# Performance work log

Hardware: AMD Instinct MI355X
Metric: run time of the kernel (lower is better)

The kernel has to match this reference:

```python
import math
import jax, jax.numpy as jnp
from jax import lax
import numpy as np

D_MODEL = 2048
BATCH = 16
SEQ = 256
DEPTH = 4
DEC_BATCH = 4
DEC_SEQ = 1024
PAST_LEN = 256

GRID_W = 64
MLA_HEADS = 8
MLA_NOPE = 128
MLA_ROPE = 64
MLA_V = 128
Q_LORA = 512
KV_LORA = 256
MLA_WIDTH = MLA_HEADS * MLA_V
FNET_GROUPS = 4
FNET_GROUP_DIM = 128
FNET_WIDTH = FNET_GROUPS * FNET_GROUP_DIM
RWKV_HEADS = 8
RWKV_HEAD_DIM = 64
RWKV_WIDTH = RWKV_HEADS * RWKV_HEAD_DIM
W_LORA = 64
A_LORA = 64
G_LORA = 128
MIX_WIDTH = MLA_WIDTH + FNET_WIDTH + RWKV_WIDTH
IN_SIZES = (Q_LORA, KV_LORA, MLA_ROPE, FNET_WIDTH, 3 * RWKV_WIDTH, W_LORA, A_LORA, G_LORA)
IN_WIDTH = Q_LORA + KV_LORA + MLA_ROPE + FNET_WIDTH + 3 * RWKV_WIDTH + W_LORA + A_LORA + G_LORA
D_FF = 5632
CONV_W = 3
QUERY_BLOCK = 128
ROPE_BASE = 10000.0
EPS = 1e-6
GN_EPS = 64e-5
DECAY_SCALE = math.exp(-0.5)


def _split(x, sizes):
    idx = np.cumsum(sizes)[:-1].tolist()
    return jnp.split(x, idx, axis=-1)


def rmsnorm(x, g):
    x32 = x.astype(jnp.float32)
    y = x32 * lax.rsqrt(jnp.mean(x32 * x32, axis=-1, keepdims=True) + EPS)
    return (y * g.astype(jnp.float32)).astype(x.dtype)


def dwconv3(x, w):
    xp = jnp.pad(x, ((0, 0), (1, 1), (0, 0)))
    return xp[:, :-2] * w[0] + xp[:, 1:-1] * w[1] + xp[:, 2:] * w[2]


def rope_tables(T, dtype):
    rows = T // GRID_W
    t = jnp.arange(rows * GRID_W)
    row = (t // GRID_W).astype(jnp.float32)
    col = (t % GRID_W).astype(jnp.float32)
    n = MLA_ROPE // 4
    inv = ROPE_BASE ** (-jnp.arange(n, dtype=jnp.float32) / n)
    ang = jnp.concatenate([row[:, None] * inv, col[:, None] * inv], axis=-1)
    return jnp.cos(ang).astype(dtype), jnp.sin(ang).astype(dtype)


def apply_rope(x, cos, sin):
    half = MLA_ROPE // 2
    x1, x2 = x[..., :half], x[..., half:]
    return jnp.concatenate([x1 * cos - x2 * sin, x1 * sin + x2 * cos], axis=-1)


def up_kv(c_kv, w_ukv):
    B, T, _ = c_kv.shape
    kv = (c_kv @ w_ukv).reshape(B, T, MLA_HEADS, MLA_NOPE + MLA_V)
    return kv[..., :MLA_NOPE], kv[..., MLA_NOPE:]


def block_attention(q_nope, q_rope, k_nope, k_rope, v):
    B, Tq, H, _ = q_nope.shape
    nb = Tq // QUERY_BLOCK
    scale = (MLA_NOPE + MLA_ROPE) ** -0.5

    def one_block(qs):
        qn, qr = qs
        s = jnp.einsum('bqhd,bkhd->bhqk', qn, k_nope) + jnp.einsum('bqhd,bkd->bhqk', qr, k_rope)
        p = jax.nn.softmax(s.astype(jnp.float32) * scale, axis=-1).astype(v.dtype)
        return jnp.einsum('bhqk,bkhd->bqhd', p, v)

    qn = q_nope.reshape(B, nb, QUERY_BLOCK, H, MLA_NOPE).swapaxes(0, 1)
    qr = q_rope.reshape(B, nb, QUERY_BLOCK, H, MLA_ROPE).swapaxes(0, 1)
    out = lax.map(one_block, (qn, qr))
    return out.swapaxes(0, 1).reshape(B, Tq, H * MLA_V)


def fourier_mix(xf):
    B, T, _ = xf.shape
    z = xf.astype(jnp.float32).reshape(B, T, FNET_GROUPS, FNET_GROUP_DIM)
    out = jnp.fft.fft2(z, axes=(1, 3), norm='ortho').real
    return out.reshape(B, T, FNET_WIDTH).astype(xf.dtype)


def rwkv_scan(r, w, kt, v, kh, a, s0):
    def step(S, inp):
        r_t, w_t, k_t, v_t, kh_t, a_t = inp
        sk = jnp.einsum('bhvk,bhk->bhv', S, kh_t)
        S = (S * w_t[:, :, None, :] - sk[..., None] * (a_t * kh_t)[:, :, None, :]
             + v_t[..., None] * k_t[:, :, None, :])
        return S, jnp.einsum('bhvk,bhk->bhv', S, r_t)

    xs = tuple(jnp.moveaxis(t, 1, 0) for t in (r, w, kt, v, kh, a))
    S, ys = lax.scan(step, s0, xs)
    return jnp.moveaxis(ys, 0, 1), S


def rwkv_mix(rkv, w_lo, a_lo, g_lo, p, s0_f, s0_b):
    B, T, _ = rkv.shape
    f32 = jnp.float32
    r, k, v = jnp.split(dwconv3(rkv, p['rwkv_conv']).astype(f32), 3, axis=-1)
    w_lo, a_lo, g_lo = w_lo.astype(f32), a_lo.astype(f32), g_lo.astype(f32)
    w = jnp.exp(-DECAY_SCALE * jax.nn.sigmoid(
        p['rwkv_w0'][:, None, None, :] + jnp.einsum('btr,drc->dbtc', jnp.tanh(w_lo), p['rwkv_w2'])))
    a = jax.nn.sigmoid(p['rwkv_a0'][:, None, None, :] + jnp.einsum('btr,drc->dbtc', a_lo, p['rwkv_a2']))
    g = jax.nn.sigmoid(g_lo) @ p['rwkv_g2']

    def heads(t):
        return t.reshape(t.shape[:-1] + (RWKV_HEADS, RWKV_HEAD_DIM))

    kappa = heads(k * p['rwkv_k_k'])
    kh = kappa * lax.rsqrt(jnp.sum(kappa * kappa, axis=-1, keepdims=True) + EPS)
    kt = heads(k * (1.0 + (a - 1.0) * p['rwkv_k_a']))
    rh, vh, wh, ah = heads(r), heads(v), heads(w), heads(a)
    y_f, S_f = rwkv_scan(rh, wh[0], kt[0], vh, kh, ah[0], s0_f.astype(f32))

    def flip(t):
        return t[:, ::-1]

    y_b, S_b = rwkv_scan(flip(rh), flip(wh[1]), flip(kt[1]), flip(vh), flip(kh), flip(ah[1]),
                         s0_b.astype(f32))
    y = y_f + flip(y_b)
    mu = jnp.mean(y, axis=-1, keepdims=True)
    var = jnp.mean((y - mu) ** 2, axis=-1, keepdims=True)
    yn = ((y - mu) * lax.rsqrt(var + GN_EPS)).reshape(B, T, RWKV_WIDTH) * p['rwkv_gn_g'] + p['rwkv_gn_b']
    bonus = jnp.sum(rh[None] * kt * heads(p['rwkv_r_k']), axis=-1, keepdims=True).sum(0) * vh
    out = (yn + bonus.reshape(B, T, RWKV_WIDTH)) * g
    return out.astype(rkv.dtype), S_f, S_b


def mixers(h, p, ctx, rope):
    B, T, _ = h.shape
    q_dn, kv_dn, k_rope, xf, rkv, w_lo, a_lo, g_lo = _split(h @ p['w_in'], IN_SIZES)
    q = (rmsnorm(q_dn, p['g_q_norm']) @ p['w_uq']).reshape(B, T, MLA_HEADS, MLA_NOPE + MLA_ROPE)
    q_nope, q_rope = q[..., :MLA_NOPE], q[..., MLA_NOPE:]
    c_kv = rmsnorm(kv_dn, p['g_kv_norm'])
    k_nope, v = up_kv(c_kv, p['w_ukv'])
    if ctx is None:
        k_nope_all, k_rope_all, v_all = k_nope, k_rope, v
        s0_f = jnp.zeros((B, RWKV_HEADS, RWKV_HEAD_DIM, RWKV_HEAD_DIM), jnp.float32)
        s0_b = s0_f
    else:
        ctx_ckv, ctx_krope, s0_f, s0_b = ctx
        cos, sin = rope
        q_rope = apply_rope(q_rope, cos[:, None], sin[:, None])
        k_rope_lat = apply_rope(k_rope, cos, sin)
        ck_nope, cv = up_kv(ctx_ckv.astype(h.dtype), p['w_ukv'])
        k_nope_all = jnp.concatenate([ck_nope, k_nope], axis=1)
        k_rope_all = jnp.concatenate([ctx_krope.astype(h.dtype), k_rope_lat], axis=1)
        v_all = jnp.concatenate([cv, v], axis=1)
    attn = block_attention(q_nope, q_rope, k_nope_all, k_rope_all, v_all)
    four = fourier_mix(xf)
    rw, S_f, S_b = rwkv_mix(rkv, w_lo, a_lo, g_lo, p, s0_f, s0_b)
    mix = jnp.concatenate([attn, four, rw], axis=-1)
    return mix, (c_kv, k_rope, S_f, S_b)


def conv_ffn(h, p):
    u = dwconv3(h @ p['ffn_w_up'], p['ffn_conv']) + p['ffn_conv_b']
    gate, val = jnp.split(u, 2, axis=-1)
    return (jax.nn.silu(gate) * val) @ p['ffn_w_down']


def trunk_layer(x, mod, p, ctx, rope):
    sh1, sc1, g1, sh2, sc2, g2 = jnp.split(mod[:, None, :].astype(x.dtype), 6, axis=-1)
    h = rmsnorm(x, p['g_pre_mix']) * (1.0 + sc1) + sh1
    mix, side = mixers(h, p, ctx, rope)
    x = x + g1 * rmsnorm(mix @ p['w_out'], p['g_post_mix'])
    h = rmsnorm(x, p['g_pre_ffn']) * (1.0 + sc2) + sh2
    x = x + g2 * rmsnorm(conv_ffn(h, p), p['g_post_ffn'])
    return x, side


def setup_inputs(seed: int = 0) -> dict:
    key = jax.random.key(seed)
    ks = jax.random.split(key, 40)

    def nrm(i, shape, scale):
        return jax.random.normal(ks[i], shape, jnp.float32) * scale

    L = DEPTH
    R = RWKV_WIDTH
    return {
        'x_prompt': nrm(0, (BATCH, SEQ, D_MODEL), 1.0),
        'x_sample': nrm(1, (DEC_BATCH, DEC_SEQ, D_MODEL), 1.0),
        'cache_mla_ckv': nrm(2, (DEC_BATCH, L, PAST_LEN, KV_LORA), 1.0),
        'cache_mla_krope': nrm(3, (DEC_BATCH, L, PAST_LEN, MLA_ROPE), 1.0),
        'state_rwkv': nrm(4, (DEC_BATCH, L, 2, RWKV_HEADS, RWKV_HEAD_DIM, RWKV_HEAD_DIM), 0.1),
        'c': nrm(5, (DEC_BATCH, D_MODEL), 1.0),
        'c_ctx': nrm(6, (D_MODEL,), 1.0),
        'w_mod': nrm(7, (L, D_MODEL, 6 * D_MODEL), 0.5 * D_MODEL ** -0.5),
        'b_mod': nrm(8, (L, 6 * D_MODEL), 0.01),
        'g_pre_mix': 1.0 + nrm(9, (L, D_MODEL), 0.05),
        'g_post_mix': 1.0 + nrm(10, (L, D_MODEL), 0.05),
        'g_pre_ffn': 1.0 + nrm(11, (L, D_MODEL), 0.05),
        'g_post_ffn': 1.0 + nrm(12, (L, D_MODEL), 0.05),
        'w_in': nrm(13, (L, D_MODEL, IN_WIDTH), D_MODEL ** -0.5),
        'g_q_norm': 1.0 + nrm(14, (L, Q_LORA), 0.05),
        'w_uq': nrm(15, (L, Q_LORA, MLA_HEADS * (MLA_NOPE + MLA_ROPE)), Q_LORA ** -0.5),
        'g_kv_norm': 1.0 + nrm(16, (L, KV_LORA), 0.05),
        'w_ukv': nrm(17, (L, KV_LORA, MLA_HEADS * (MLA_NOPE + MLA_V)), KV_LORA ** -0.5),
        'rwkv_conv': nrm(18, (L, CONV_W, 3 * R), CONV_W ** -0.5),
        'rwkv_w0': nrm(19, (L, 2, R), 1.0),
        'rwkv_w2': nrm(20, (L, 2, W_LORA, R), 0.5 * W_LORA ** -0.5),
        'rwkv_a0': nrm(21, (L, 2, R), 0.5),
        'rwkv_a2': nrm(22, (L, 2, A_LORA, R), 0.5 * A_LORA ** -0.5),
        'rwkv_g2': nrm(23, (L, G_LORA, R), G_LORA ** -0.5),
        'rwkv_k_k': 0.85 + nrm(24, (L, R), 0.05),
        'rwkv_k_a': 1.0 + nrm(25, (L, R), 0.05),
        'rwkv_r_k': nrm(26, (L, R), 0.1),
        'rwkv_gn_g': 1.0 + nrm(27, (L, R), 0.05),
        'rwkv_gn_b': nrm(28, (L, R), 0.01),
        'w_out': nrm(29, (L, MIX_WIDTH, D_MODEL), MIX_WIDTH ** -0.5),
        'ffn_w_up': nrm(30, (L, D_MODEL, 2 * D_FF), D_MODEL ** -0.5),
        'ffn_conv': nrm(31, (L, CONV_W, 2 * D_FF), CONV_W ** -0.5),
        'ffn_conv_b': nrm(32, (L, 2 * D_FF), 0.01),
        'ffn_w_down': nrm(33, (L, D_FF, D_MODEL), D_FF ** -0.5),
    }


def reference(x_prompt, x_sample, cache_mla_ckv, cache_mla_krope, state_rwkv, c, c_ctx,
              w_mod, b_mod, g_pre_mix, g_post_mix, g_pre_ffn, g_post_ffn,
              w_in, g_q_norm, w_uq, g_kv_norm, w_ukv,
              rwkv_conv, rwkv_w0, rwkv_w2, rwkv_a0, rwkv_a2, rwkv_g2,
              rwkv_k_k, rwkv_k_a, rwkv_r_k, rwkv_gn_g, rwkv_gn_b,
              w_out, ffn_w_up, ffn_conv, ffn_conv_b, ffn_w_down):
# ... rest of the reference not shown
```

## Files before the change

kernel.hip:

```cpp
#include <hip/hip_runtime.h>
#include <cstdio>
#include <cstdint>
namespace pg8 {
#define PG8_LAS __attribute__((address_space(3)))
typedef unsigned short bf16_t;
typedef short bf16x8 __attribute__((ext_vector_type(8)));
typedef float f32x4 __attribute__((ext_vector_type(4)));
typedef unsigned u32x4 __attribute__((ext_vector_type(4)));
constexpr int BM = 256, BK = 64, HALF = 128, HTB = HALF * BK * 2  , STAGE_BYTES = 8 * HTB, NXCD = 8, WGM = 8;

__host__ __device__ __forceinline__ int lds_byte(int r, int c) { const int st = (r >> 4) * 2 + (c >> 5), rr = r & 15, cc = c & 31, ob = rr * 64 + cc * 2; return st * 1024 + (ob ^ (((ob >> 9) & 1) << 5)); }
__host__ __device__ __forceinline__ void stage_rc(int b, int& R, int& C) { const int st = b / 1024, sb = b % 1024, swz = sb ^ (((sb >> 9) & 1) << 5); R = (st >> 1) * 16 + swz / 64; C = (st & 1) * 32 + (swz % 64) / 2; }
__host__ __device__ __forceinline__ int perm32(int rho) { const int n = rho >> 4, i = rho & 15; return 8 * (i >> 2) + 4 * n + (i & 3); }

struct Unit { int pm, pn; };
struct Gemm { const bf16_t* A; const bf16_t* Bt; int M, N, K, lda; };

struct StaticOrder {
    int nM, nN, nwg, G, c;
    __host__ __device__ void init(int M, int N, int G_, int c_) { nM = M / BM; nN = N / BM; nwg = nM * nN; G = G_; c = c_; }
    __host__ __device__ bool next(int i, Unit& u) const {
        const long L = (long)i * G + c; if (L >= nwg) return false;
        int wgid = (int)L; { const int q = nwg / NXCD, r = nwg % NXCD, xcd = wgid % NXCD, off = wgid / NXCD; wgid = (xcd < r ? xcd * (q + 1) : r * (q + 1) + (xcd - r) * q) + off; }
        const int nig = WGM * nN, gid = wgid / nig, fm = gid * WGM, gsz = (nM - fm) < WGM ? (nM - fm) : WGM;
// ... 323 lines not shown
}
__device__ __forceinline__ float sigmoidf_(float x) { return 1.0f / (1.0f + __expf(-x)); }
#define XB_TMO      128
#define XB_XCNT(j)  (256  + 64 * (j))
#define XB_XSUB(j)  (1280 + 64 * (j))
#define XB_XGEN(j)  (2304 + 64 * (j))
#define XB_TOP      3328
#define XB_TOPGEN   3392
#define XCD_BAR_WORDS 3456
#define XB_SPIN_CAP (1u << 18)

__device__ __forceinline__ unsigned xb_ld(unsigned* p)              { return __hip_atomic_load(p, __ATOMIC_RELAXED, __HIP_MEMORY_SCOPE_AGENT); }
__device__ __forceinline__ unsigned xb_add(unsigned* p, unsigned v) { return __hip_atomic_fetch_add(p, v, __ATOMIC_RELAXED, __HIP_MEMORY_SCOPE_AGENT); }
__device__ __forceinline__ unsigned xb_xcc_id() { return (unsigned)__builtin_amdgcn_s_getreg((3 << 11) | 20) & 0xFu; }
#define XB_SPIN(cond, bar) do { unsigned _sp = 0; while (cond) { __builtin_amdgcn_s_sleep(1); \
    if ((++_sp & 255u) == 0u) { if (xb_ld(&(bar)[XB_TMO])) break; if (_sp > XB_SPIN_CAP) { atomicAdd(&(bar)[XB_TMO], 1u); break; } } } } while (0)

struct XcdBarrier {
    unsigned* bar; unsigned x;
    volatile LAS unsigned* st;
};

__device__ __forceinline__ XcdBarrier xcd_barrier_post(unsigned* bar, volatile LAS unsigned* st) {
    XcdBarrier b; b.bar = bar; b.x = xb_xcc_id(); b.st = st;
    if (threadIdx.x == 0) (void)xb_add(&bar[XB_XCNT(b.x)], 1u);
    return b;
}
__device__ __forceinline__ void xcd_barrier_complete(unsigned* bar, unsigned x, unsigned& nloc, unsigned& nx) {
    const unsigned G = gridDim.x * gridDim.y * gridDim.z;
    unsigned sum, cnt, mine, sp = 0u;
    for (;;) {
        sum = 0u; cnt = 0u; mine = 0u;
#pragma unroll
        for (unsigned j = 0; j < 16; ++j) { const unsigned c = xb_ld(&bar[XB_XCNT(j)]); sum += c; cnt += (c > 0u) ? 1u : 0u; mine = (j == x) ? c : mine; }
        if (sum == G) break;
        __builtin_amdgcn_s_sleep(1);
        if ((++sp & 255u) == 0u) { if (xb_ld(&bar[XB_TMO])) break; if (sp > XB_SPIN_CAP) { atomicAdd(&bar[XB_TMO], 1u); break; } }
    }
    nloc = mine > 0u ? mine : 1u; nx = cnt > 0u ? cnt : 1u;
}

__device__ __forceinline__ void xcd_barrier(const XcdBarrier& b) {
    asm volatile("s_waitcnt vmcnt(0)" ::: "memory");
    __syncthreads();
    if (threadIdx.x == 0) {
        unsigned* bar = b.bar;
        __builtin_amdgcn_s_waitcnt(0);
        unsigned nloc = b.st[0], nx = b.st[1];
        if (nloc == 0u) { xcd_barrier_complete(bar, b.x, nloc, nx); b.st[0] = nloc; b.st[1] = nx; }
        const unsigned old = xb_add(&bar[XB_XSUB(b.x)], 1u);
        const unsigned gen = old / nloc;
        if (old + 1u == (gen + 1u) * nloc) {
            __builtin_amdgcn_fence(__ATOMIC_RELEASE, "agent");
            asm volatile("s_waitcnt vmcnt(0)" ::: "memory");
            const unsigned og = xb_add(&bar[XB_TOP], 1u);
            const unsigned tg = og / nx;
            if (og + 1u == (tg + 1u) * nx) xb_add(&bar[XB_TOPGEN], 1u);
            else XB_SPIN(xb_ld(&bar[XB_TOPGEN]) == tg, bar);
            __builtin_amdgcn_fence(__ATOMIC_ACQUIRE, "agent");
            xb_add(&bar[XB_XGEN(b.x)], 1u);
            asm volatile("s_waitcnt vmcnt(0)" ::: "memory");
        } else {
            XB_SPIN(xb_ld(&bar[XB_XGEN(b.x)]) == gen, bar);
            __builtin_amdgcn_fence(__ATOMIC_ACQUIRE, "agent");
            asm volatile("s_waitcnt vmcnt(0)" ::: "memory");
        }
    }
    __syncthreads();
}

struct Frame {
    LAS unsigned char* lds;
    volatile LAS unsigned* MISC;
    gu32* ctl;
    int tid, lane, wave, vcu, G;
    const float* const* in;
    float* out; unsigned char* ws;
};
#define WSP(T, off) ((T*)(F.ws + (off)))

template <bool FFNPERM = false> __device__ __forceinline__ void p0_transpose_item(const float* W, int K, int N, bf16* WT, LAS float* scr, int item, int lane) {
    const int nblk = N / 32, kb = item / nblk, nb = item % nblk, k0 = 64 * kb, n0 = 32 * nb;
    const int d0 = !FFNPERM ? n0 : (n0 < DFF ? 256 * (n0 >> 7) + (n0 & 127) : 256 * ((n0 - DFF) >> 7) + 128 + ((n0 - DFF) & 127));
#pragma unroll 8
    for (int i = 0; i < 32; ++i) { const int kk = 2 * i + (lane >> 5); scr[kk * 33 + (lane & 31)] = W[(size_t)(k0 + kk) * N + n0 + (lane & 31)]; }
    LDS_WAIT(); asm volatile("" ::: "memory");
    const int c = lane & 7;
#pragma unroll
    for (int j = 0; j < 4; ++j) { const int n = (lane >> 3) + 8 * j; const LAS float* s = scr + (8 * c) * 33 + n;
        v4u o; o.x = cvtpk(s[0 * 33], s[1 * 33]); o.y = cvtpk(s[2 * 33], s[3 * 33]); o.z = cvtpk(s[4 * 33], s[5 * 33]); o.w = cvtpk(s[6 * 33], s[7 * 33]);
        *(GAS v4u*)(WT + (size_t)(d0 + n) * K + k0 + 8 * c) = o; }
    LDS_WAIT(); asm volatile("" ::: "memory");
}
constexpr int I_IN = (DM / 64) * (INW / 32), I_UQ = (512 / 64) * (QW / 32), I_UKV = (256 / 64) * (2048 / 32), I_OUT = (DM / 64) * (DM / 32), I_UP = (DM / 64) * (UPN / 32), I_DN = (DFF / 64) * (DM / 32);
constexpr int I_LAYER = I_IN + I_UQ + I_UKV + I_OUT + I_UP + I_DN;
__device__ __forceinline__ void convert_wave_item(Frame& F, int l, int r, LAS float* scr) {
    if (r < I_IN) { p0_transpose_item(F.in[I_WIN] + (size_t)l * DM * INW, DM, INW, WSP(bf16, WS_WIN) + (size_t)l * INP * DM, scr, r, F.lane); return; } r -= I_IN;
    if (r < I_UQ) { p0_transpose_item(F.in[I_WUQ] + (size_t)l * 512 * QW, 512, QW, WSP(bf16, WS_WUQ) + (size_t)l * QW * 512, scr, r, F.lane); return; } r -= I_UQ;
    if (r < I_UKV) { p0_transpose_item(F.in[I_WUKV] + (size_t)l * 256 * 2048, 256, 2048, WSP(bf16, WS_WUKV) + (size_t)l * 2048 * 256, scr, r, F.lane); return; } r -= I_UKV;
    if (r < I_OUT) { p0_transpose_item(F.in[I_WOUT] + (size_t)l * DM * DM, DM, DM, WSP(bf16, WS_WOUT) + (size_t)l * DM * DM, scr, r, F.lane); return; } r -= I_OUT;
    if (r < I_UP) { p0_transpose_item<true>(F.in[I_WUP] + (size_t)l * DM * UPN, DM, UPN, WSP(bf16, WS_WUP) + (size_t)l * UPN * DM, scr, r, F.lane); return; } r -= I_UP;
    p0_transpose_item(F.in[I_WDOWN] + (size_t)l * DFF * DM, DFF, DM, WSP(bf16, WS_WDN) + (size_t)l * DM * DFF, scr, r, F.lane);
}
__device__ __forceinline__ void mod_block_item(Frame& F, int l, int ch) {
    LAS float* sc = (LAS float*)(F.lds);
    LAS float* red = (LAS float*)(F.lds + 40960);
    for (int i = F.tid; i < 5 * 2048; i += 512) { const int cd = i >> 11, k = i & 2047; const float x = (cd == 0) ? F.in[I_CCTX][k] : F.in[I_C][(cd - 1) * 2048 + k]; sc[i] = x * sigmoidf_(x); }
    __syncthreads();
    const int kh = F.lane >> 5, c4 = F.lane & 31;
    const float* wp = F.in[I_WMOD] + (size_t)l * DM * 12288 + (size_t)ch * 128 + 4 * c4;
    f32x4 a0 = {0.f, 0.f, 0.f, 0.f}, a1 = a0, a2 = a0, a3 = a0, a4 = a0;
#pragma unroll 8
    for (int i = 0; i < 128; ++i) { const int k = 256 * F.wave + 2 * i + kh; const f32x4 wv = *(const f32x4*)(wp + (size_t)k * 12288);
        a0 += wv * sc[k]; a1 += wv * sc[2048 + k]; a2 += wv * sc[4096 + k]; a3 += wv * sc[6144 + k]; a4 += wv * sc[8192 + k]; }
    const int part = F.wave * 2 + kh;
    *(LAS f32x4*)(red + (part * 5 + 0) * 128 + 4 * c4) = a0; *(LAS f32x4*)(red + (part * 5 + 1) * 128 + 4 * c4) = a1; *(LAS f32x4*)(red + (part * 5 + 2) * 128 + 4 * c4) = a2;
    *(LAS f32x4*)(red + (part * 5 + 3) * 128 + 4 * c4) = a3; *(LAS f32x4*)(red + (part * 5 + 4) * 128 + 4 * c4) = a4;
    __syncthreads();
    for (int i = F.tid; i < 640; i += 512) { const int cd = i >> 7, col = i & 127; float s = F.in[I_BMOD][(size_t)l * 12288 + ch * 128 + col];
#pragma unroll
        for (int p = 0; p < 16; ++p) s += red[(p * 5 + cd) * 128 + col];
        WSP(float, WS_MOD)[((size_t)l * 5 + cd) * 12288 + ch * 128 + col] = s; }
    __syncthreads();
}
__device__ __forceinline__ void p0_prologue(Frame& F) {
    LAS float* scr = (LAS float*)(F.lds + RING_OFF + F.wave * 16384);
    const int gw = F.vcu * NWAVES + F.wave, NGW = F.G * NWAVES;
    for (int it = gw; it < I_LAYER; it += NGW) convert_wave_item(F, 0, it, scr);
    const long gt = (long)F.vcu * 512 + F.tid, NGT = (long)F.G * 512;
    for (long i = gt; i < (long)DEPTH * (INP - INW) * DM / 8; i += NGT) { const int l = (int)(i / ((INP - INW) * DM / 8)); const long r = i % ((INP - INW) * DM / 8);
        *(v4u*)(WSP(bf16, WS_WIN) + (size_t)l * INP * DM + (size_t)INW * DM + r * 8) = (v4u){0u, 0u, 0u, 0u}; }
    for (long i = gt; i < (long)DEPTH * LORAN * 256; i += NGT) { const int l = (int)(i / (LORAN * 256)), n = (int)((i / 256) % LORAN), k = (int)(i & 255);
        float v = 0.f;
        if (n < 1024) { if (k < 64) v = F.in[I_RW2][(((size_t)l * 2 + (n >> 9)) * 64 + k) * 512 + (n & 511)]; }
        else if (n < 2048) { if (k >= 64 && k < 128) v = F.in[I_RA2][(((size_t)l * 2 + ((n - 1024) >> 9)) * 64 + (k - 64)) * 512 + (n & 511)]; }
        else { if (k >= 128) v = F.in[I_RG2][((size_t)l * 128 + (k - 128)) * 512 + (n - 2048)]; }
        WSP(bf16, WS_WL)[i] = f2bf(v); }
    for (long i = gt; i < 1024 * 512; i += NGT) { const int n = (int)(i >> 9), k = (int)(i & 511), g = n >> 8, j = n & 255, g2 = k >> 7, c = k & 127;
        float v = 0.f; if (g == g2) { const int m = (c * (j & 127)) & 127; v = (j < 128) ? cospif((float)m * (1.0f / 64.0f)) : sinpif((float)m * (1.0f / 64.0f)); }
        WSP(bf16, WS_MBD)[i] = f2bf(v); }
    for (long i = gt; i < 256 * 512; i += NGT) { const int tp = (int)(i >> 9), t = (int)(i & 511), m = (tp * (t & 255)) & 255; const float sc = 0.005524271728019903f;
        const float v = (t < 256) ? cospif((float)m * (1.0f / 128.0f)) : -sinpif((float)m * (1.0f / 128.0f)); WSP(bf16, WS_P256)[i] = f2bf(v * sc); }
    for (long i = gt; i < 1024 * 2048; i += NGT) { const int tp = (int)(i >> 11), t = (int)(i & 2047), m = (tp * (t & 1023)) & 1023; const float sc = 0.0027621358640099515f;
        const float v = (t < 1024) ? cospif((float)m * (1.0f / 512.0f)) : -sinpif((float)m * (1.0f / 512.0f)); WSP(bf16, WS_P1024)[i] = f2bf(v * sc); }
    for (long i = gt; i < 1024 * 32; i += NGT) { const int t = (int)(i >> 5), ii = (int)(i & 31); const float pos = (ii < 16) ? (float)(t >> 6) : (float)(t & 63);
        const float inv = exp2f(-(float)(ii & 15) * (13.287712379549449f / 16.0f)); const float ang = pos * inv;
        WSP(float, WS_ROPE)[i] = cosf(ang); WSP(float, WS_ROPE)[1024 * 32 + i] = sinf(ang); }
    __syncthreads();
    for (int it = F.vcu; it < 96; it += F.G) mod_block_item(F, 0, it);
}

template <int MODE> __device__ __forceinline__ void norm_phase(Frame& F, int l) {
    LAS float* vA = (LAS float*)(F.lds); LAS float* vB = vA + 2048; LAS float* vC = vB + 2048;
    const float* MOD = WSP(float, WS_MOD);
    const bool doh = (MODE != 2) || (l < DEPTH - 1);
    for (int ch = F.vcu; ch < NTOK / 32; ch += F.G) {
        const int row0 = 32 * ch, cond = row0 < NCTX ? 0 : 1 + ((row0 - NCTX) >> 10);
        __syncthreads();
        { const int col = 4 * F.tid;
          if (MODE != 0) { const float* gate = MOD + ((size_t)l * 5 + cond) * 12288 + (MODE == 1 ? 4096 : 10240) + col; const float* gp = F.in[MODE == 1 ? I_GPOSTMIX : I_GPOSTFFN] + (size_t)l * DM + col;
              *(LAS f32x4*)(vA + col) = *(const f32x4*)gate * *(const f32x4*)gp; }
          if (doh) { const int ln = (MODE == 2) ? l + 1 : l; const float* mb = MOD + ((size_t)ln * 5 + cond) * 12288;
              const float* gpre = F.in[MODE == 1 ? I_GPREFFN : I_GPREMIX] + (size_t)ln * DM + col;
              const float* scp = mb + (MODE == 1 ? 8192 : 2048) + col; const float* shp = mb + (MODE == 1 ? 6144 : 0) + col;
              *(LAS f32x4*)(vB + col) = *(const f32x4*)gpre * (*(const f32x4*)scp + 1.0f); *(LAS f32x4*)(vC + col) = *(const f32x4*)shp; } }
        __syncthreads();
        for (int rr = 0; rr < 4; ++rr) {
            const int row = row0 + 4 * F.wave + rr;
            float* xrow = F.out + OUT_X + (size_t)row * DM;
            f32x4 x[8];
            if (MODE == 0) { const float* src = row < NCTX ? F.in[I_XP] + (size_t)row * DM : F.in[I_XS] + (size_t)(row - NCTX) * DM;
#pragma unroll
                for (int j = 0; j < 8; ++j) x[j] = *(const f32x4*)(src + 4 * F.lane + 256 * j); }
            else { const float* orow = WSP(float, WS_O) + (size_t)row * DM; f32x4 o[8]; float ss = 0.f;
#pragma unroll
                for (int j = 0; j < 8; ++j) { o[j] = *(const f32x4*)(orow + 4 * F.lane + 256 * j); x[j] = *(const f32x4*)(xrow + 4 * F.lane + 256 * j); ss += o[j].x * o[j].x + o[j].y * o[j].y + o[j].z * o[j].z + o[j].w * o[j].w; }
                const float rs = rsqrtf(wave_sum(ss) * (1.0f / DM) + EPS);
#pragma unroll
                for (int j = 0; j < 8; ++j) x[j] += *(const LAS f32x4*)(vA + 4 * F.lane + 256 * j) * (o[j] * rs); }
#pragma unroll
            for (int j = 0; j < 8; ++j) *(f32x4*)(xrow + 4 * F.lane + 256 * j) = x[j];
            if (doh) { float ss = 0.f;
#pragma unroll
                for (int j = 0; j < 8; ++j) ss += x[j].x * x[j].x + x[j].y * x[j].y + x[j].z * x[j].z + x[j].w * x[j].w;
                const float rs = rsqrtf(wave_sum(ss) * (1.0f / DM) + EPS);
                bf16* hrow = WSP(bf16, WS_H) + (size_t)row * DM;
#pragma unroll
                for (int j = 0; j < 8; ++j) { const f32x4 hv = (x[j] * rs) * *(const LAS f32x4*)(vB + 4 * F.lane + 256 * j) + *(const LAS f32x4*)(vC + 4 * F.lane + 256 * j);
                    v2u w; w.x = cvtpk(hv.x, hv.y); w.y = cvtpk(hv.z, hv.w); *(v2u*)(hrow + 4 * F.lane + 256 * j) = w; } }
        }
    }
}

__device__ __forceinline__ int kv_row(int row) { return row < NCTX ? row : NCTX + ((row - NCTX) >> 10) * 1280 + 256 + ((row - NCTX) & 1023); }
__device__ __forceinline__ void prep_phase(Frame& F, int l) {
    const int gw = F.vcu * NWAVES + F.wave, NGW = F.G * NWAVES, lane = F.lane;
    const bf16* PROJ = WSP(bf16, WS_PROJ);
    for (int row = gw; row < NTOK; row += NGW) {
        const bf16* pr = PROJ + (size_t)row * INP;
        const int kvr = kv_row(row);
        { const bf16x8 qv = *(const bf16x8*)(pr + 8 * lane); float q[8]; float ss = 0.f;
#pragma unroll
          for (int e = 0; e < 8; ++e) { q[e] = bf2f(qv[e]); ss += q[e] * q[e]; }
          const float rs = rsqrtf(wave_sum(ss) * (1.0f / 512.0f) + EPS);
          const float* g = F.in[I_GQ] + (size_t)l * 512 + 8 * lane; const f32x4 g0 = *(const f32x4*)g, g1 = *(const f32x4*)(g + 4);
          v4u w; w.x = cvtpk(q[0] * rs * g0.x, q[1] * rs * g0.y); w.y = cvtpk(q[2] * rs * g0.z, q[3] * rs * g0.w); w.z = cvtpk(q[4] * rs * g1.x, q[5] * rs * g1.y); w.w = cvtpk(q[6] * rs * g1.z, q[7] * rs * g1.w);
          *(v4u*)(WSP(bf16, WS_QN) + (size_t)row * 512 + 8 * lane) = w; }
        { const s16x4 kvv = *(const s16x4*)(pr + OFF_KV + 4 * lane); f32x4 kv = {bf2f(kvv[0]), bf2f(kvv[1]), bf2f(kvv[2]), bf2f(kvv[3])};
          const float rs = rsqrtf(wave_sum(kv.x * kv.x + kv.y * kv.y + kv.z * kv.z + kv.w * kv.w) * (1.0f / 256.0f) + EPS);
          kv = kv * rs * *(const f32x4*)(F.in[I_GKV] + (size_t)l * 256 + 4 * lane);
          v2u w; w.x = cvtpk(kv.x, kv.y); w.y = cvtpk(kv.z, kv.w); *(v2u*)(WSP(bf16, WS_CKVA) + (size_t)kvr * 256 + 4 * lane) = w;
          if (row < NCTX) *(f32x4*)(F.out + OUT_CKV + ((size_t)((row >> 8) * DEPTH + l) * 256 + (row & 255)) * 256 + 4 * lane) = kv; }
        { const float kr = bf2f((short)pr[OFF_KR + lane]); float val = kr;
          if (row < NCTX) F.out[OUT_KR + ((size_t)((row >> 8) * DEPTH + l) * 256 + (row & 255)) * 64 + lane] = kr;
          else { const int t = (row - NCTX) & 1023, i = lane & 31; const float c = WSP(float, WS_ROPE)[t * 32 + i], s = WSP(float, WS_ROPE)[1024 * 32 + t * 32 + i];
              const float other = __shfl_xor(kr, 32); val = (lane < 32) ? kr * c - other * s : other * s + kr * c; }
          WSP(bf16, WS_KR)[(size_t)kvr * 64 + lane] = f2bf(val); }
        { bf16* al = WSP(bf16, WS_AL) + (size_t)row * 256;
          al[lane] = f2bf(tanhf(bf2f((short)pr[OFF_WLO + lane]))); al[64 + lane] = pr[OFF_ALO + lane];
          const unsigned gg = *(const unsigned*)(pr + OFF_GLO + 2 * lane); *(unsigned*)(al + 128 + 2 * lane) = cvtpk(sigmoidf_(__uint_as_float(gg << 16)), sigmoidf_(__uint_as_float(gg & 0xffff0000u))); }
    }
    for (int it = gw; it < (NTOK / 32) * 24; it += NGW) {
        const int chunk = it / 24, grp = it % 24, row0 = 32 * chunk, which = grp >> 3, hh = grp & 7;
        const int s0 = row0 < NCTX ? (row0 & ~255) : NCTX + ((row0 - NCTX) & ~1023), send = s0 + (row0 < NCTX ? 256 : 1024);
        const int ch = 64 * grp + lane, cc = 64 * hh + lane;
        const float* cw = F.in[I_RCONV] + (size_t)l * 3 * 1536;
        const float w0 = cw[ch], w1 = cw[1536 + ch], w2 = cw[3072 + ch];
        const float kk = F.in[I_RKK][(size_t)l * 512 + cc];
        float* dst = WSP(float, which == 0 ? WS_RC : (which == 1 ? WS_KC : WS_VC));
        const bf16* src = PROJ + OFF_RKV + ch;
        float prev = row0 > s0 ? bf2f((short)src[(size_t)(row0 - 1) * INP]) : 0.f, cur = bf2f((short)src[(size_t)row0 * INP]);
#pragma unroll 4
        for (int i = 0; i < 32; ++i) { const int row = row0 + i; const float nxt = (row + 1 < send) ? bf2f((short)src[(size_t)(row + 1) * INP]) : 0.f;
            const float o = prev * w0 + cur * w1 + nxt * w2; dst[(size_t)row * 512 + cc] = o;
            if (which == 1) { const float kap = o * kk; const float ss = wave_sum(kap * kap); if (lane == 0) WSP(float, WS_NK)[row * 8 + hh] = rsqrtf(ss + EPS); }
            prev = cur; cur = nxt; }
    }
    { const long gt = (long)F.vcu * 512 + F.tid, NGT = (long)F.G * 512;
      for (long i = gt; i < 1024 * 64; i += NGT) { const int r = (int)(i >> 6), c4 = (int)(i & 63) * 4, b = r >> 8, j = r & 255;
          const f32x4 v = *(const f32x4*)(F.in[I_CKV] + (((size_t)b * DEPTH + l) * 256 + j) * 256 + c4); v2u w; w.x = cvtpk(v.x, v.y); w.y = cvtpk(v.z, v.w);
          *(v2u*)(WSP(bf16, WS_CKVA) + (size_t)(NCTX + b * 1280 + j) * 256 + c4) = w; }
      for (long i = gt; i < 1024 * 16; i += NGT) { const int r = (int)(i >> 4), c4 = (int)(i & 15) * 4, b = r >> 8, j = r & 255;
          const f32x4 v = *(const f32x4*)(F.in[I_CKR] + (((size_t)b * DEPTH + l) * 256 + j) * 64 + c4); v2u w; w.x = cvtpk(v.x, v.y); w.y = cvtpk(v.z, v.w);
          *(v2u*)(WSP(bf16, WS_KR) + (size_t)(NCTX + b * 1280 + j) * 64 + c4) = w; } }
}

__device__ __forceinline__ void post_phase(Frame& F, int l) {
    const int gw = F.vcu * NWAVES + F.wave, NGW = F.G * NWAVES, lane = F.lane;
    for (int row = gw; row < NTOK; row += NGW) {
#pragma unroll
        for (int h = 0; h < 8; ++h) { const int c = 64 * h + lane;
            const float y = WSP(float, WS_YF)[(size_t)row * 512 + c] + WSP(float, WS_YB)[(size_t)row * 512 + c];
            const float mu = wave_sum(y) * (1.0f / 64.0f); const float d = y - mu; const float var = wave_sum(d * d) * (1.0f / 64.0f);
            const float yn = d * rsqrtf(var + GN_EPS) * F.in[I_GNG][(size_t)l * 512 + c] + F.in[I_GNB][(size_t)l * 512 + c];
            const float bonus = WSP(float, WS_BON)[(size_t)row * 8 + h] + WSP(float, WS_BON)[(size_t)NTOK * 8 + (size_t)row * 8 + h];
            const float o = (yn + bonus * WSP(float, WS_VC)[(size_t)row * 512 + c]) * bf2f((short)WSP(bf16, WS_LORA)[(size_t)row * LORAN + 2048 + c]);
            WSP(bf16, WS_MIX)[(size_t)row * DM + 1536 + c] = f2bf(o); }
    }
}

__device__ __forceinline__ void ffn_fix_phase(Frame& F, int l) {
    const long gt = (long)F.vcu * 512 + F.tid, NGT = (long)F.G * 512;
    const float* cw = F.in[I_FCONV] + (size_t)l * 3 * UPN; const float* cb = F.in[I_FCONVB] + (size_t)l * UPN; const float* HG = WSP(float, WS_HALO);
    for (long i = gt; i < 12L * DFF; i += NGT) { const int sb = (int)(i / DFF), c = (int)(i % DFF), pmA = 16 + 4 * (sb / 3) + (sb % 3), pn = c >> 7, ch = c & 127;
        const float* hA = HG + ((size_t)(pmA * (DFF / 128) + pn) * 4) * 256 + ch; const float* hB = hA + (size_t)(DFF / 128) * 4 * 256;
        const float wg0 = cw[c], wg1 = cw[UPN + c], wg2 = cw[2 * UPN + c], wv0 = cw[DFF + c], wv1 = cw[UPN + DFF + c], wv2 = cw[2 * UPN + DFF + c], bg = cb[c], bv = cb[DFF + c];
        const float gA254 = hA[2 * 256], gA255 = hA[3 * 256], gB0 = hB[0], gB1 = hB[256], vA254 = hA[2 * 256 + 128], vA255 = hA[3 * 256 + 128], vB0 = hB[128], vB1 = hB[256 + 128];
        { const float g = wg0 * gA254 + wg1 * gA255 + wg2 * gB0 + bg, v = wv0 * vA254 + wv1 * vA255 + wv2 * vB0 + bv; WSP(bf16, WS_ACT)[(size_t)(256 * pmA + 255) * DFF + c] = f2bf(g * sigmoidf_(g) * v); }
        { const float g = wg0 * gA255 + wg1 * gB0 + wg2 * gB1 + bg, v = wv0 * vA255 + wv1 * vB0 + wv2 * vB1 + bv; WSP(bf16, WS_ACT)[(size_t)(256 * pmA + 256) * DFF + c] = f2bf(g * sigmoidf_(g) * v); } }
}

constexpr int SC_STEP = 448, SC_BUF = 32 * SC_STEP;
__device__ __forceinline__ void scan_unit(Frame& F, int l, int s, int h, int d) {
    const int tid = F.tid, lane = F.lane, wv = F.wave;
    const int T = s < 16 ? 256 : 1024, row0 = s < 16 ? 256 * s : NCTX + 1024 * (s - 16), NCH = T / 32;
    LAS float* SV = (LAS float*)F.lds;
    LAS float* YS = (LAS float*)(F.lds + 2 * SC_BUF * 4);
    const int rp = lane >> 4, kq = lane & 15, rowA = 8 * wv + 2 * rp;
    f32x2 ST[4];
    if (s >= 16) { const float* sp = F.in[I_ST] + ((((size_t)(s - 16) * DEPTH + l) * 2 + d) * 8 + h) * 4096 + rowA * 64 + 4 * kq; const f32x4 a = *(const f32x4*)sp, b = *(const f32x4*)(sp + 64);
#pragma unroll
        for (int k = 0; k < 4; ++k) ST[k] = (f32x2){a[k], b[k]}; }
    else {
#pragma unroll
        for (int k = 0; k < 4; ++k) ST[k] = (f32x2){0.f, 0.f}; }
    const int si = tid >> 4, sj = tid & 15, sn = sj * 4, cbase = 64 * h + sn;
    const f32x4 w0v = *(const f32x4*)(F.in[I_RW0] + ((size_t)l * 2 + d) * 512 + cbase), a0v = *(const f32x4*)(F.in[I_RA0] + ((size_t)l * 2 + d) * 512 + cbase);
    const f32x4 kkv = *(const f32x4*)(F.in[I_RKK] + (size_t)l * 512 + cbase), kav = *(const f32x4*)(F.in[I_RKA] + (size_t)l * 512 + cbase), rkv = *(const f32x4*)(F.in[I_RRK] + (size_t)l * 512 + cbase);
    float* Yout = WSP(float, d == 0 ? WS_YF : WS_YB); float* BON = WSP(float, WS_BON) + (size_t)d * NTOK * 8;
    const float* RC = WSP(float, WS_RC); const float* KC = WSP(float, WS_KC); const float* VC = WSP(float, WS_VC); const float* NK = WSP(float, WS_NK); const bf16* LORA = WSP(bf16, WS_LORA);
    f32x4 gr, gk, gv, gwp, gap; float gnk;
#define SCAN_ROW(c) (row0 + (d == 0 ? 32 * (c) + si : T - 1 - (32 * (c) + si)))
#define SCAN_LOADG(c) do { const size_t row_ = (size_t)SCAN_ROW(c); gr = *(const f32x4*)(RC + row_ * 512 + cbase); gk = *(const f32x4*)(KC + row_ * 512 + cbase); gv = *(const f32x4*)(VC + row_ * 512 + cbase); \
        { const s16x4 a_ = *(const s16x4*)(LORA + row_ * LORAN + d * 512 + cbase), b_ = *(const s16x4*)(LORA + row_ * LORAN + 1024 + d * 512 + cbase); \
          gwp = (f32x4){bf2f(a_[0]), bf2f(a_[1]), bf2f(a_[2]), bf2f(a_[3])}; gap = (f32x4){bf2f(b_[0]), bf2f(b_[1]), bf2f(b_[2]), bf2f(b_[3])}; } gnk = NK[row_ * 8 + h]; } while (0)
#define SCAN_WRITES(buf, c) do { const f32x4 kh_ = gk * kkv * gnk; f32x4 w_, a_; \
        _Pragma("unroll") for (int e = 0; e < 4; ++e) { w_[e] = __expf(-DECAY_SCALE * sigmoidf_(w0v[e] + gwp[e])); a_[e] = sigmoidf_(a0v[e] + gap[e]); } \
        const f32x4 b_ = a_ * kh_, kt_ = gk * ((a_ - 1.0f) * kav + 1.0f); const f32x4 bb_ = gr * rkv * kt_, br4_ = b_ * gr, kr4_ = kt_ * gr; \
        const float bon_ = allred16((bb_.x + bb_.y) + (bb_.z + bb_.w)), br_ = allred16((br4_.x + br4_.y) + (br4_.z + br4_.w)), ktr_ = allred16((kr4_.x + kr4_.y) + (kr4_.z + kr4_.w)); \
        if (sj == 0) BON[(size_t)SCAN_ROW(c) * 8 + h] = bon_; \
        LAS float* p_ = SV + (buf) * SC_BUF + si * SC_STEP; *(LAS f32x4*)(p_ + sn) = w_; *(LAS f32x4*)(p_ + 64 + sn) = kh_; *(LAS f32x4*)(p_ + 128 + sn) = b_; *(LAS f32x4*)(p_ + 192 + sn) = kt_; \
        *(LAS f32x4*)(p_ + 256 + sn) = gr; *(LAS f32x4*)(p_ + 320 + 8 * sj) = (f32x4){gv.x, gv.y, br_, ktr_}; *(LAS f32x4*)(p_ + 324 + 8 * sj) = (f32x4){gv.z, gv.w, br_, ktr_}; } while (0)
    SCAN_LOADG(0); SCAN_WRITES(0, 0); __syncthreads();
    const int vo = 4 * kq, ao = 320 + 4 * (4 * wv + rp);
    for (int c = 0; c < NCH; ++c) {
        if (c + 1 < NCH) SCAN_LOADG(c + 1);
        const LAS float* sv = SV + (c & 1) * SC_BUF; LAS float* ys = YS + (c & 1) * 2048;
        f32x4 w4 = *(const LAS f32x4*)(sv + vo), kh4 = *(const LAS f32x4*)(sv + 64 + vo), b4 = *(const LAS f32x4*)(sv + 128 + vo), kt4 = *(const LAS f32x4*)(sv + 192 + vo), r4 = *(const LAS f32x4*)(sv + 256 + vo), ax = *(const LAS f32x4*)(sv + ao);
#pragma unroll 4
        for (int i = 0; i < 32; ++i) {
            const LAS float* pn = sv + ((i + 1) & 31) * SC_STEP;
            const f32x4 nw = *(const LAS f32x4*)(pn + vo), nkh = *(const LAS f32x4*)(pn + 64 + vo), nb = *(const LAS f32x4*)(pn + 128 + vo), nkt = *(const LAS f32x4*)(pn + 192 + vo), nr = *(const LAS f32x4*)(pn + 256 + vo), nax = *(const LAS f32x4*)(pn + ao);
            f32x2 SW[4];
#pragma unroll
            for (int k = 0; k < 4; ++k) SW[k] = ST[k] * w4[k];
            f32x2 P = ST[0] * kh4[0], A = SW[0] * r4[0];
#pragma unroll
            for (int k = 1; k < 4; ++k) { P += ST[k] * kh4[k]; A += SW[k] * r4[k]; }
            float p0 = P.x, p1 = P.y, q0 = A.x, q1 = A.y;
            p0 += dpp_mov<0xB1>(p0); p1 += dpp_mov<0xB1>(p1); q0 += dpp_mov<0xB1>(q0); q1 += dpp_mov<0xB1>(q1);
            p0 += dpp_mov<0x4E>(p0); p1 += dpp_mov<0x4E>(p1); q0 += dpp_mov<0x4E>(q0); q1 += dpp_mov<0x4E>(q1);
            p0 += dpp_mov<0x141>(p0); p1 += dpp_mov<0x141>(p1); q0 += dpp_mov<0x141>(q0); q1 += dpp_mov<0x141>(q1);
            p0 += dpp_mov<0x140>(p0); p1 += dpp_mov<0x140>(p1); q0 += dpp_mov<0x140>(q0); q1 += dpp_mov<0x140>(q1);
            const f32x2 SK = {p0, p1}, V2 = {ax.x, ax.y};
            const f32x2 Y = (f32x2){q0, q1} - SK * ax.z + V2 * ax.w;
#pragma unroll
            for (int k = 0; k < 4; ++k) ST[k] = SW[k] - SK * b4[k] + V2 * kt4[k];
            if (kq == 0) *(LAS f32x2*)(ys + i * 64 + rowA) = Y;
            w4 = nw; kh4 = nkh; b4 = nb; kt4 = nkt; r4 = nr; ax = nax;
        }
        if (c + 1 < NCH) SCAN_WRITES((c + 1) & 1, c + 1);
        __syncthreads();
        *(f32x4*)(Yout + (size_t)SCAN_ROW(c) * 512 + cbase) = *(const LAS f32x4*)(ys + si * 64 + sn);
    }
    if (s < 16) { float* op = F.out + OUT_ST + ((((size_t)s * DEPTH + l) * 2 + d) * 8 + h) * 4096 + rowA * 64 + 4 * kq;
        *(f32x4*)op = (f32x4){ST[0].x, ST[1].x, ST[2].x, ST[3].x}; *(f32x4*)(op + 64) = (f32x4){ST[0].y, ST[1].y, ST[2].y, ST[3].y}; }
#undef SCAN_ROW
#undef SCAN_LOADG
#undef SCAN_WRITES
}
// ... 171 lines not shown
        if (F.tid == 0) F.MISC[0] = __hip_atomic_fetch_add(ctr, 1u, RLX_AGENT);
        __syncthreads();
        const int u = (int)F.MISC[0];
        if (u >= ntot) break;
        { int t_ = threadIdx.x; asm volatile("" : "+v"(t_)); F.tid = t_; F.lane = t_ & 63; F.wave = __builtin_amdgcn_readfirstlane(t_ >> 6); }
        if (u >= NUNITS) {
            if (u < NUNITS + NCVU) { LAS float* scr = (LAS float*)(F.lds + RING_OFF + F.wave * 16384); const int base = (u - NUNITS) * CV_PER_UNIT + F.wave * (CV_PER_UNIT / NWAVES);
                for (int i = 0; i < CV_PER_UNIT / NWAVES; ++i) if (base + i < I_LAYER) convert_wave_item(F, l + 1, base + i, scr); }
            else mod_block_item(F, l + 1, u - NUNITS - NCVU);
            continue;
        }
        int ty, a, b, c;
        if (u < 64) { ty = 0; a = 16 + (u >> 4); b = (u & 15) >> 1; c = u & 1; }
        else if (u < 192) { const int i = u - 64; ty = 1; a = 16 + (i >> 5); b = (i >> 2) & 7; c = i & 3; }
        else if (u < 256) { const int i = u - 192; ty = 2; a = 16 + (i >> 4); b = (i >> 2) & 3; c = i & 3; }
        else if (u < 512) { const int i = u - 256; ty = 0; a = i >> 4; b = (i & 15) >> 1; c = i & 1; }
        else if (u < 640) { const int i = u - 512; ty = 1; a = i >> 3; b = i & 7; c = 0; }
        else { const int i = u - 640; ty = 2; a = i >> 2; b = i & 3; c = 0; }
        if (ty == 0) scan_unit(F, l, a, b, c); else if (ty == 1) attn_unit(F, a, b, c); else four_unit(F, a, b, c);
    }
}

#ifndef MK_MODE
#define MK_MODE 1
#endif
struct Args { const float* in[NIN]; float* out; unsigned char* ws; int ph_lo, ph_hi, li, pad; };
__global__ void __launch_bounds__(NWAVES * 64, 2) mk_fwd(Args args) {
    extern __shared__ __attribute__((aligned(16))) unsigned char lds_raw[];
    Frame F;
    F.lds = (LAS unsigned char*)lds_raw;
    F.MISC = (volatile LAS unsigned*)(F.lds + MISC_OFF);
    F.tid = threadIdx.x; F.lane = F.tid & 63; F.wave = __builtin_amdgcn_readfirstlane(F.tid >> 6);
    F.G = gridDim.x; { const int bx = blockIdx.x; F.vcu = (F.G % 8 == 0) ? (bx % 8) * (F.G / 8) + bx / 8 : bx; }
    F.in = args.in; F.out = args.out; F.ws = args.ws; F.ctl = (gu32*)(args.ws + WS_CTL);
    for (int u = F.tid; u < (LDS_BYTES - LDSCTL_OFF) / 4; u += NWAVES * 64) ((LAS unsigned*)(F.lds + LDSCTL_OFF))[u] = 0u;
    __syncthreads();
    const int lo = args.ph_lo, hi = args.ph_hi;
    XcdBarrier bar; bar.bar = (unsigned*)(F.ctl + CW_BAR) + args.li * XCD_BAR_WORDS; bar.x = 0; bar.st = nullptr;
    if (hi - lo > 1) bar = xcd_barrier_post((unsigned*)(F.ctl + CW_BAR) + args.li * XCD_BAR_WORDS, F.MISC + 8);
#ifdef ONLY
#define KIND_ON(x) ((x) == ONLY)
#else
#define KIND_ON(x) true
#endif
#define IN(k) (lo <= (k) && (k) < hi)
#ifndef REPMASK
#define REPMASK 0
#endif
#define NREP(kind) (1 + ((REPMASK >> (kind)) & 1))
#define RELANE() do { int t_ = threadIdx.x; asm volatile("" : "+v"(t_)); F.tid = t_; F.lane = t_ & 63; F.wave = __builtin_amdgcn_readfirstlane(t_ >> 6); } while (0)
#define SEAM(k) do { if (IN(k) && IN((k) + 1)) xcd_barrier(bar); } while (0)
    const int cb = (int)blockIdx.x;

    if (KIND_ON(0) && IN(0)) { for (int rep = 0; rep < NREP(0); ++rep) { RELANE(); p0_prologue(F); } SEAM(0); }
    if (KIND_ON(1) && IN(1)) { for (int rep = 0; rep < NREP(1); ++rep) { RELANE(); norm_phase<0>(F, 0); } SEAM(1); }
    for (int l = 0; l < DEPTH; ++l) {
        const int pb = 2 + 11 * l;
        if (KIND_ON(2) && IN(pb + 0)) {
            for (int rep = 0; rep < NREP(2); ++rep) {
            pg8::Gemm g{WSP(bf16, WS_H), WSP(bf16, WS_WIN) + (size_t)l * INP * DM, NTOK, INP, DM, DM}; pg8::StaticOrder S; S.init(NTOK, INP, F.G, cb);
            pg8::EpiAny E{(void*)WSP(bf16, WS_PROJ), INP, 0};
            pg8::gemm_phase<pg8::EpiAny, pg8::StaticOrder, true, true>(F.lds + RING_OFF, g, S, E); }
            SEAM(pb + 0);
        }
        if (KIND_ON(3) && IN(pb + 1)) { for (int rep = 0; rep < NREP(3); ++rep) { RELANE(); prep_phase(F, l); } SEAM(pb + 1); }
        if (KIND_ON(4) && IN(pb + 2)) {
            for (int gi = 0; gi < 4 * NREP(4); ++gi) {
                const bf16* A_; const bf16* B_; void* O_; int M_, N_, K_, f_, rot_, lda_;
                if ((gi & 3) == 0) { A_ = WSP(bf16, WS_QN); B_ = WSP(bf16, WS_WUQ) + (size_t)l * QW * 512; O_ = WSP(bf16, WS_Q); M_ = NTOK; N_ = QW; K_ = 512; f_ = 0; rot_ = 0; lda_ = 512; }
                else if ((gi & 3) == 1) { A_ = WSP(bf16, WS_PROJ) + OFF_XF; B_ = WSP(bf16, WS_MBD); O_ = WSP(bf16, WS_Y); M_ = NTOK; N_ = 1024; K_ = 512; f_ = 0; rot_ = 192; lda_ = INP; }
                else if ((gi & 3) == 2) { A_ = WSP(bf16, WS_CKVA); B_ = WSP(bf16, WS_WUKV) + (size_t)l * 2048 * 256; O_ = WSP(bf16, WS_KV); M_ = KVROWS; N_ = 2048; K_ = 256; f_ = 0; rot_ = 64; lda_ = 256; }
                else { A_ = WSP(bf16, WS_AL); B_ = WSP(bf16, WS_WL) + (size_t)l * LORAN * 256; O_ = WSP(bf16, WS_LORA); M_ = NTOK; N_ = LORAN; K_ = 256; f_ = 0; rot_ = 96; lda_ = 256; }
                pg8::Gemm g{A_, B_, M_, N_, K_, lda_}; pg8::StaticOrder S; S.init(M_, N_, F.G, (cb + F.G - rot_ % F.G) % F.G);
                pg8::EpiAny E{O_, N_, f_};
                pg8::gemm_phase<pg8::EpiAny, pg8::StaticOrder, true, true>(F.lds + RING_OFF, g, S, E);
            }
            SEAM(pb + 2);
        }
        if (KIND_ON(5) && IN(pb + 3)) { for (int rep = 0; rep < NREP(5); ++rep) { RELANE(); mixer_phase(F, l + 4 * rep); } SEAM(pb + 3); }
        if (KIND_ON(6) && IN(pb + 4)) { for (int rep = 0; rep < NREP(6); ++rep) { RELANE(); post_phase(F, l); } SEAM(pb + 4); }
        if (KIND_ON(7) && IN(pb + 5)) {
            for (int rep = 0; rep < NREP(7); ++rep) {
            pg8::Gemm g{WSP(bf16, WS_MIX), WSP(bf16, WS_WOUT) + (size_t)l * DM * DM, NTOK, DM, DM, DM}; pg8::StaticOrder S; S.init(NTOK, DM, F.G, cb);
            pg8::EpiAny E{(void*)WSP(float, WS_O), DM, 1};
            pg8::gemm_phase<pg8::EpiAny, pg8::StaticOrder, true, true>(F.lds + RING_OFF, g, S, E); }
            SEAM(pb + 5);
        }
        if (KIND_ON(8) && IN(pb + 6)) { RELANE(); norm_phase<1>(F, l); SEAM(pb + 6); }
        if (KIND_ON(9) && IN(pb + 7)) {
            for (int rep = 0; rep < NREP(9); ++rep) {
            pg8::Gemm g{WSP(bf16, WS_H), WSP(bf16, WS_WUP) + (size_t)l * UPN * DM, NTOK, UPN, DM, DM}; pg8::StaticOrder S; S.init(NTOK, UPN, F.G, cb);
            pg8::EpiFfnAct E{WSP(bf16, WS_ACT), DFF, DFF, UPN, F.in[I_FCONV] + (size_t)l * 3 * UPN, F.in[I_FCONVB] + (size_t)l * UPN, WSP(float, WS_HALO), F.lds + HALO_OFF};
            pg8::gemm_phase<pg8::EpiFfnAct, pg8::StaticOrder, true, true>(F.lds + RING_OFF, g, S, E); }
            SEAM(pb + 7);
        }
        if (KIND_ON(10) && IN(pb + 8)) { for (int rep = 0; rep < NREP(10); ++rep) { RELANE(); ffn_fix_phase(F, l); } SEAM(pb + 8); }
        if (KIND_ON(11) && IN(pb + 9)) {
            for (int rep = 0; rep < NREP(11); ++rep) {
            pg8::Gemm g{WSP(bf16, WS_ACT), WSP(bf16, WS_WDN) + (size_t)l * DM * DFF, NTOK, DM, DFF, DFF}; pg8::StaticOrder S; S.init(NTOK, DM, F.G, cb);
            pg8::EpiAny E{(void*)WSP(float, WS_O), DM, 1};
            pg8::gemm_phase<pg8::EpiAny, pg8::StaticOrder, true, true>(F.lds + RING_OFF, g, S, E); }
            SEAM(pb + 9);
        }
        if (KIND_ON(12) && IN(pb + 10)) { RELANE(); norm_phase<2>(F, l); SEAM(pb + 10); }
    }
#undef IN
#undef SEAM
}

extern "C" void kernel_launch(void* const* d_in, const int* in_sizes, int n_in, void* d_out, int out_size, void* d_ws, size_t ws_size, hipStream_t stream) {
    static int grid = 0;
    if (grid == 0) {
        if (n_in != NIN || (size_t)out_size != OUT_END || ws_size < WS_END) { fprintf(stderr, "kernel_launch: built for %d inputs, %zu outputs, >= %zu bytes of workspace; got n_in %d, out %d, ws %zu; nothing launched\n", NIN, (size_t)OUT_END, (size_t)WS_END, n_in, out_size, ws_size); grid = -1; return; }
        int dev = 0, cus = 0, per_cu = 0;
        if (hipGetDevice(&dev) != hipSuccess || hipDeviceGetAttribute(&cus, hipDeviceAttributeMultiprocessorCount, dev) != hipSuccess) { fprintf(stderr, "kernel_launch: device query failed\n"); grid = -1; return; }
        if (hipFuncSetAttribute((const void*)mk_fwd, hipFuncAttributeMaxDynamicSharedMemorySize, LDS_BYTES) != hipSuccess) { fprintf(stderr, "kernel_launch: hipFuncSetAttribute failed\n"); grid = -1; return; }
        if (hipOccupancyMaxActiveBlocksPerMultiprocessor(&per_cu, (const void*)mk_fwd, NWAVES * 64, LDS_BYTES) != hipSuccess || per_cu < 1)
            fprintf(stderr, "kernel_launch: note: occupancy query reports %d workgroups per CU\n", per_cu);
        (void)hipGetLastError();
        grid = cus;
    }
    if (grid < 0) return;
    if (hipMemsetAsync((char*)d_ws + WS_CTL, 0, CTL_BYTES, stream) != hipSuccess) { fprintf(stderr, "kernel_launch: memset failed\n"); return; }
    Args a{};
    for (int i = 0; i < NIN; ++i) a.in[i] = (const float*)d_in[i];
    a.out = (float*)d_out; a.ws = (unsigned char*)d_ws; a.pad = 0;
#if MK_MODE == 1
    const int nl = 1; const int cuts[2] = {0, NPHASES};
#else
    const int nl = NPHASES; int cuts[NPHASES + 1]; for (int i = 0; i <= NPHASES; ++i) cuts[i] = i;
#endif
    for (int li = 0; li < nl; ++li) {
        a.ph_lo = cuts[li]; a.ph_hi = cuts[li + 1]; a.li = li;
        hipLaunchKernelGGL(mk_fwd, dim3(grid), dim3(NWAVES * 64), LDS_BYTES, stream, a);
        const hipError_t le = hipPeekAtLastError();
        if (le != hipSuccess) { fprintf(stderr, "kernel_launch: launch %d failed: %s\n", li, hipGetErrorName(le)); break; }
    }
}
```

Measured before the change: 5.574 ms.

## Store projection outputs as bf16 and batch global loads in several phases

Measured after the change: 5.184 ms. -7.0%, faster.

```diff
diff --git a/kernel.hip b/kernel.hip
--- a/kernel.hip
+++ b/kernel.hip
@@ -429,8 +429,11 @@
 template <bool FFNPERM = false> __device__ __forceinline__ void p0_transpose_item(const float* W, int K, int N, bf16* WT, LAS float* scr, int item, int lane) {
     const int nblk = N / 32, kb = item / nblk, nb = item % nblk, k0 = 64 * kb, n0 = 32 * nb;
     const int d0 = !FFNPERM ? n0 : (n0 < DFF ? 256 * (n0 >> 7) + (n0 & 127) : 256 * ((n0 - DFF) >> 7) + 128 + ((n0 - DFF) & 127));
-#pragma unroll 8
-    for (int i = 0; i < 32; ++i) { const int kk = 2 * i + (lane >> 5); scr[kk * 33 + (lane & 31)] = W[(size_t)(k0 + kk) * N + n0 + (lane & 31)]; }
+    float v[32];
+#pragma unroll
+    for (int i = 0; i < 32; ++i) v[i] = W[(size_t)(k0 + 2 * i + (lane >> 5)) * N + n0 + (lane & 31)];
+#pragma unroll
+    for (int i = 0; i < 32; ++i) scr[(2 * i + (lane >> 5)) * 33 + (lane & 31)] = v[i];
     LDS_WAIT(); asm volatile("" ::: "memory");
     const int c = lane & 7;
 #pragma unroll
@@ -519,9 +522,9 @@
             if (MODE == 0) { const float* src = row < NCTX ? F.in[I_XP] + (size_t)row * DM : F.in[I_XS] + (size_t)(row - NCTX) * DM;
 #pragma unroll
                 for (int j = 0; j < 8; ++j) x[j] = *(const f32x4*)(src + 4 * F.lane + 256 * j); }
-            else { const float* orow = WSP(float, WS_O) + (size_t)row * DM; f32x4 o[8]; float ss = 0.f;
-#pragma unroll
-                for (int j = 0; j < 8; ++j) { o[j] = *(const f32x4*)(orow + 4 * F.lane + 256 * j); x[j] = *(const f32x4*)(xrow + 4 * F.lane + 256 * j); ss += o[j].x * o[j].x + o[j].y * o[j].y + o[j].z * o[j].z + o[j].w * o[j].w; }
+            else { const bf16* orow = WSP(bf16, WS_O) + (size_t)row * DM; f32x4 o[8]; float ss = 0.f;
+#pragma unroll
+                for (int j = 0; j < 8; ++j) { const s16x4 ov = *(const s16x4*)(orow + 4 * F.lane + 256 * j); o[j] = (f32x4){bf2f(ov[0]), bf2f(ov[1]), bf2f(ov[2]), bf2f(ov[3])}; x[j] = *(const f32x4*)(xrow + 4 * F.lane + 256 * j); ss += o[j].x * o[j].x + o[j].y * o[j].y + o[j].z * o[j].z + o[j].w * o[j].w; }
                 const float rs = rsqrtf(wave_sum(ss) * (1.0f / DM) + EPS);
 #pragma unroll
                 for (int j = 0; j < 8; ++j) x[j] += *(const LAS f32x4*)(vA + 4 * F.lane + 256 * j) * (o[j] * rs); }
@@ -576,12 +579,13 @@
         const float kk = F.in[I_RKK][(size_t)l * 512 + cc];
         float* dst = WSP(float, which == 0 ? WS_RC : (which == 1 ? WS_KC : WS_VC));
         const bf16* src = PROJ + OFF_RKV + ch;
-        float prev = row0 > s0 ? bf2f((short)src[(size_t)(row0 - 1) * INP]) : 0.f, cur = bf2f((short)src[(size_t)row0 * INP]);
-#pragma unroll 4
-        for (int i = 0; i < 32; ++i) { const int row = row0 + i; const float nxt = (row + 1 < send) ? bf2f((short)src[(size_t)(row + 1) * INP]) : 0.f;
-            const float o = prev * w0 + cur * w1 + nxt * w2; dst[(size_t)row * 512 + cc] = o;
-            if (which == 1) { const float kap = o * kk; const float ss = wave_sum(kap * kap); if (lane == 0) WSP(float, WS_NK)[row * 8 + hh] = rsqrtf(ss + EPS); }
-            prev = cur; cur = nxt; }
+        bf16 xv[34];
+#pragma unroll
+        for (int i = 0; i < 34; ++i) { const int row = row0 - 1 + i; xv[i] = (row >= s0 && row < send) ? src[(size_t)row * INP] : (bf16)0; }
+#pragma unroll
+        for (int i = 0; i < 32; ++i) { const int row = row0 + i;
+            const float o = bf2f((short)xv[i]) * w0 + bf2f((short)xv[i + 1]) * w1 + bf2f((short)xv[i + 2]) * w2; dst[(size_t)row * 512 + cc] = o;
+            if (which == 1) { const float kap = o * kk; const float ss = wave_sum(kap * kap); if (lane == 0) WSP(float, WS_NK)[row * 8 + hh] = rsqrtf(ss + EPS); } }
     }
     { const long gt = (long)F.vcu * 512 + F.tid, NGT = (long)F.G * 512;
       for (long i = gt; i < 1024 * 64; i += NGT) { const int r = (int)(i >> 6), c4 = (int)(i & 63) * 4, b = r >> 8, j = r & 255;
@@ -595,14 +599,17 @@
 __device__ __forceinline__ void post_phase(Frame& F, int l) {
     const int gw = F.vcu * NWAVES + F.wave, NGW = F.G * NWAVES, lane = F.lane;
     for (int row = gw; row < NTOK; row += NGW) {
+        float y[8], vv[8], gg[8], bo[8];
 #pragma unroll
         for (int h = 0; h < 8; ++h) { const int c = 64 * h + lane;
-            const float y = WSP(float, WS_YF)[(size_t)row * 512 + c] + WSP(float, WS_YB)[(size_t)row * 512 + c];
-            const float mu = wave_sum(y) * (1.0f / 64.0f); const float d = y - mu; const float var = wave_sum(d * d) * (1.0f / 64.0f);
+            y[h] = WSP(float, WS_YF)[(size_t)row * 512 + c] + WSP(float, WS_YB)[(size_t)row * 512 + c]; vv[h] = WSP(float, WS_VC)[(size_t)row * 512 + c];
+            gg[h] = bf2f((short)WSP(bf16, WS_LORA)[(size_t)row * LORAN + 2048 + c]);
+            bo[h] = WSP(float, WS_BON)[(size_t)row * 8 + h] + WSP(float, WS_BON)[(size_t)NTOK * 8 + (size_t)row * 8 + h]; }
+#pragma unroll
+        for (int h = 0; h < 8; ++h) { const int c = 64 * h + lane;
+            const float mu = wave_sum(y[h]) * (1.0f / 64.0f); const float d = y[h] - mu; const float var = wave_sum(d * d) * (1.0f / 64.0f);
             const float yn = d * rsqrtf(var + GN_EPS) * F.in[I_GNG][(size_t)l * 512 + c] + F.in[I_GNB][(size_t)l * 512 + c];
-            const float bonus = WSP(float, WS_BON)[(size_t)row * 8 + h] + WSP(float, WS_BON)[(size_t)NTOK * 8 + (size_t)row * 8 + h];
-            const float o = (yn + bonus * WSP(float, WS_VC)[(size_t)row * 512 + c]) * bf2f((short)WSP(bf16, WS_LORA)[(size_t)row * LORAN + 2048 + c]);
-            WSP(bf16, WS_MIX)[(size_t)row * DM + 1536 + c] = f2bf(o); }
+            WSP(bf16, WS_MIX)[(size_t)row * DM + 1536 + c] = f2bf((yn + bo[h] * vv[h]) * gg[h]); }
     }
 }
 
@@ -940,7 +947,7 @@
         if (KIND_ON(7) && IN(pb + 5)) {
             for (int rep = 0; rep < NREP(7); ++rep) {
             pg8::Gemm g{WSP(bf16, WS_MIX), WSP(bf16, WS_WOUT) + (size_t)l * DM * DM, NTOK, DM, DM, DM}; pg8::StaticOrder S; S.init(NTOK, DM, F.G, cb);
-            pg8::EpiAny E{(void*)WSP(float, WS_O), DM, 1};
+            pg8::EpiAny E{(void*)WSP(bf16, WS_O), DM, 0};
             pg8::gemm_phase<pg8::EpiAny, pg8::StaticOrder, true, true>(F.lds + RING_OFF, g, S, E); }
             SEAM(pb + 5);
         }
@@ -956,7 +963,7 @@
         if (KIND_ON(11) && IN(pb + 9)) {
             for (int rep = 0; rep < NREP(11); ++rep) {
             pg8::Gemm g{WSP(bf16, WS_ACT), WSP(bf16, WS_WDN) + (size_t)l * DM * DFF, NTOK, DM, DFF, DFF}; pg8::StaticOrder S; S.init(NTOK, DM, F.G, cb);
-            pg8::EpiAny E{(void*)WSP(float, WS_O), DM, 1};
+            pg8::EpiAny E{(void*)WSP(bf16, WS_O), DM, 0};
             pg8::gemm_phase<pg8::EpiAny, pg8::StaticOrder, true, true>(F.lds + RING_OFF, g, S, E); }
             SEAM(pb + 9);
         }
```
